# Kernel optimization log

Hardware: AMD Instinct MI355X
Metric: run time of the kernel (lower is better)

The kernel has to match this reference:

```python
"""Hybrid decoder trunk: DEPTH layers of a parallel head-group block (Hymba-style).

Each layer:
  h   = adaLN(RMSNorm(x), c)                      shift/scale from c
  u   = h @ w_in                                  one combined input projection
  mix = concat[ FoX forgetting attention (4 heads x 64),
                multi-scale causal pooling (4 groups x 64, windows 2/4/8/16),
                chunkwise retention (4 heads x 64, multi-scale decay + rotary),
                Conformer conv module (GLU -> causal depthwise k=31 -> LN -> swish; 256 ch) ]
  x   = x + gate1(c) * (mix @ w_out)              one output projection
  x   = x + gate2(c) * SwiGLU(adaLN(RMSNorm(x), c))
Final RMSNorm.

Inputs: x (BATCH, SEQ, D_MODEL) f32, c (BATCH, D_MODEL) f32, positions (BATCH, SEQ) int32,
per-layer parameters stacked along a leading DEPTH axis.
Output: (BATCH, SEQ, D_MODEL).
"""
import jax, jax.numpy as jnp
from jax import lax

D_MODEL = 1024
BATCH = 8
SEQ = 4096
DEPTH = 4

N_MIXERS = 4
GROUP_WIDTH = D_MODEL // N_MIXERS
HEAD_DIM = 64
FOX_HEADS = GROUP_WIDTH // HEAD_DIM
RET_HEADS = GROUP_WIDTH // HEAD_DIM
POOL_WINDOWS = (2, 4, 8, 16)
POOL_GROUPS = len(POOL_WINDOWS)
POOL_GROUP_DIM = GROUP_WIDTH // POOL_GROUPS
CONV_WIDTH = 31
CONV_CH = GROUP_WIDTH
N_IN = 3 * GROUP_WIDTH + FOX_HEADS + GROUP_WIDTH + 4 * GROUP_WIDTH + 2 * CONV_CH
D_FF = ((8 * D_MODEL + 3 * 256 - 1) // (3 * 256)) * 256
Q_BLOCK = 128
RET_CHUNK = 128
ROPE_BASE = 10000.0
EPS = 1e-6


def rmsnorm(x, g):
    xf = x.astype(jnp.float32)
    y = xf * lax.rsqrt(jnp.mean(xf * xf, axis=-1, keepdims=True) + EPS)
    return (y * g.astype(jnp.float32)).astype(x.dtype)


def layernorm(x, g, b):
    xf = x.astype(jnp.float32)
    mu = jnp.mean(xf, axis=-1, keepdims=True)
    var = jnp.mean(jnp.square(xf - mu), axis=-1, keepdims=True)
    y = (xf - mu) * lax.rsqrt(var + EPS)
    return (y * g.astype(jnp.float32) + b.astype(jnp.float32)).astype(x.dtype)


def rope(x, positions):
    half = x.shape[-1] // 2
    inv = ROPE_BASE ** (-jnp.arange(half, dtype=jnp.float32) / half)
    ang = positions.astype(jnp.float32)[..., None] * inv
    cos = jnp.cos(ang)[:, :, None, :]
    sin = jnp.sin(ang)[:, :, None, :]
    x1, x2 = x[..., :half], x[..., half:]
    return jnp.concatenate([x1 * cos - x2 * sin, x1 * sin + x2 * cos], axis=-1).astype(x.dtype)


def fox_attention(q, k, v, f_logit, f_bias):
    B, S, H, Dh = q.shape
    log_f = jax.nn.log_sigmoid((f_logit + f_bias).astype(jnp.float32))
    cum = jnp.cumsum(log_f, axis=1).transpose(0, 2, 1)
    key_pos = jnp.arange(S)
    scale = Dh ** -0.5

    def block(i):
        start = i * Q_BLOCK
        qb = lax.dynamic_slice_in_dim(q, start, Q_BLOCK, axis=1)
        cq = lax.dynamic_slice_in_dim(cum, start, Q_BLOCK, axis=2)
        s = jnp.einsum('bqhd,bkhd->bhqk', qb, k).astype(jnp.float32) * scale
        s = s + cq[..., :, None] - cum[:, :, None, :]
        q_pos = start + jnp.arange(Q_BLOCK)
        causal = key_pos[None, :] <= q_pos[:, None]
        s = jnp.where(causal, s, -jnp.inf)
        p = jax.nn.softmax(s, axis=-1).astype(v.dtype)
        return jnp.einsum('bhqk,bkhd->bqhd', p, v)

    out = lax.map(block, jnp.arange(S // Q_BLOCK))
    return out.transpose(1, 0, 2, 3, 4).reshape(B, S, H * Dh)


def pool_mixer(u, pool_w, pool_scale):
    B, S, _ = u.shape
    ug = u.reshape(B, S, POOL_GROUPS, POOL_GROUP_DIM)
    cs = jnp.cumsum(ug.astype(jnp.float32), axis=1)
    pos = jnp.arange(S)
    means = []
    for gi, w in enumerate(POOL_WINDOWS):
        c_g = cs[:, :, gi]
        shifted = jnp.pad(c_g, ((0, 0), (w, 0), (0, 0)))[:, :S]
        count = jnp.minimum(pos + 1, w).astype(jnp.float32)[None, :, None]
        means.append((c_g - shifted) / count)
    pooled = jnp.stack(means, axis=2)
    delta = (pooled - ug.astype(jnp.float32)).astype(u.dtype)
    mixed = jnp.einsum('bsgc,gcd->bsgd', delta, pool_w).reshape(B, S, GROUP_WIDTH)
    return mixed * pool_scale


def retention(q, k, v, g, positions, gn_g):
    B, S, H, Dh = q.shape
    q = rope(q, positions)
    k = rope(k, positions) * (Dh ** -0.5)
    log_gamma = jnp.log(1.0 - 2.0 ** (-5.0 - jnp.arange(H, dtype=jnp.float32)))
    C = RET_CHUNK
    NC = S // C
    idx = jnp.arange(C, dtype=jnp.float32)
    diff = idx[:, None] - idx[None, :]
    dmask = jnp.where(diff >= 0, jnp.exp(log_gamma[:, None, None] * jnp.maximum(diff, 0.0)), 0.0)
    zeta = jnp.exp(log_gamma[:, None] * (C - 1 - idx))
    xi = jnp.exp(log_gamma[:, None] * (idx + 1))
    chunk_decay = jnp.exp(log_gamma * C)

    qc = q.reshape(B, NC, C, H, Dh)
    kc = k.reshape(B, NC, C, H, Dh)
    vc = v.reshape(B, NC, C, H, Dh)
    intra_s = jnp.einsum('bnqhd,bnkhd->bnhqk', qc, kc) * dmask
    intra = jnp.einsum('bnhqk,bnkhe->bnqhe', intra_s, vc)
    kv = jnp.einsum('bnkhd,hk,bnkhe->bnhde', kc, zeta, vc)

    def step(state, xs):
        q_n, kv_n = xs
        cross = jnp.einsum('bqhd,bhde->bqhe', q_n, state)
        new = (state * chunk_decay[None, :, None, None] + kv_n).astype(state.dtype)
        return new, cross

    state0 = jnp.zeros((B, H, Dh, Dh), dtype=kv.dtype)
    _, cross = lax.scan(step, state0, (qc.transpose(1, 0, 2, 3, 4), kv.transpose(1, 0, 2, 3, 4)))
    cross = cross.transpose(1, 0, 2, 3, 4) * xi.T[None, None, :, :, None]
    o = (intra + cross).reshape(B, S, H, Dh).astype(jnp.float32)
    mu = jnp.mean(o, axis=-1, keepdims=True)
    var = jnp.mean(jnp.square(o - mu), axis=-1, keepdims=True)
    o = (o - mu) * lax.rsqrt(var + EPS) * gn_g.reshape(H, Dh).astype(jnp.float32)
    o = o.reshape(B, S, H * Dh).astype(g.dtype)
    return jax.nn.silu(g) * o


def conformer_conv(u, conv_w, conv_b, ln_g, ln_b):
    a, gate = jnp.split(u, 2, axis=-1)
    h = a * jax.nn.sigmoid(gate)
    h = lax.conv_general_dilated(
        h, conv_w[:, None, :], window_strides=(1,), padding=[(CONV_WIDTH - 1, 0)],
        dimension_numbers=('NWC', 'WIO', 'NWC'), feature_group_count=CONV_CH) + conv_b
    return jax.nn.silu(layernorm(h, ln_g, ln_b))


def setup_inputs(seed: int = 0) -> dict:
    key = jax.random.key(seed)
    ks = jax.random.split(key, 24)
    f32 = jnp.float32
    D, G = D_MODEL, GROUP_WIDTH
    nrm = lambda k, shape, s: jax.random.normal(k, shape, f32) * s
    return {
        "x": jax.random.normal(ks[0], (BATCH, SEQ, D), f32),
        "c": jax.random.normal(ks[1], (BATCH, D), f32),
        "positions": jnp.broadcast_to(jnp.arange(SEQ, dtype=jnp.int32)[None, :], (BATCH, SEQ)),
        "ada_w": nrm(ks[2], (DEPTH, D, 6 * D), 0.5 * D ** -0.5),
        "ada_b": nrm(ks[3], (DEPTH, 6 * D), 0.01),
        "norm_mix_g": 1.0 + nrm(ks[4], (DEPTH, D), 0.1),
        "norm_ffn_g": 1.0 + nrm(ks[5], (DEPTH, D), 0.1),
        "w_in": nrm(ks[6], (DEPTH, D, N_IN), D ** -0.5),
        "fox_fb": jax.random.uniform(ks[7], (DEPTH, FOX_HEADS), f32, 2.0, 5.0),
        "pool_w": nrm(ks[8], (DEPTH, POOL_GROUPS, POOL_GROUP_DIM, POOL_GROUP_DIM), POOL_GROUP_DIM ** -0.5),
        "pool_scale": 1.0 + nrm(ks[9], (DEPTH, G), 0.1),
        "ret_gn_g": 1.0 + nrm(ks[10], (DEPTH, G), 0.1),
        "conv_w": nrm(ks[11], (DEPTH, CONV_WIDTH, CONV_CH), CONV_WIDTH ** -0.5),
        "conv_b": nrm(ks[12], (DEPTH, CONV_CH), 0.01),
        "conv_ln_g": 1.0 + nrm(ks[13], (DEPTH, CONV_CH), 0.1),
        "conv_ln_b": nrm(ks[14], (DEPTH, CONV_CH), 0.01),
        "w_out": nrm(ks[15], (DEPTH, D, D), D ** -0.5),
        "ffn_w1": nrm(ks[16], (DEPTH, D, D_FF), D ** -0.5),
        "ffn_w3": nrm(ks[17], (DEPTH, D, D_FF), D ** -0.5),
        "ffn_w2": nrm(ks[18], (DEPTH, D_FF, D), D_FF ** -0.5),
        "final_g": 1.0 + nrm(ks[19], (D,), 0.1),
    }


def reference(x, c, positions, ada_w, ada_b, norm_mix_g, norm_ffn_g, w_in, fox_fb,
              pool_w, pool_scale, ret_gn_g, conv_w, conv_b, conv_ln_g, conv_ln_b,
              w_out, ffn_w1, ffn_w3, ffn_w2, final_g):
    B, S, _ = x.shape
    G, H, Dh = GROUP_WIDTH, FOX_HEADS, HEAD_DIM
    bounds = [G, 2 * G, 3 * G, 3 * G + H,
              4 * G + H,
              5 * G + H, 6 * G + H, 7 * G + H, 8 * G + H]
    c_act = jax.nn.silu(c)
    for l in range(DEPTH):
        mod = (c_act @ ada_w[l] + ada_b[l])[:, None, :]
        sh1, sc1, g1, sh2, sc2, g2 = jnp.split(mod, 6, axis=-1)

        h = rmsnorm(x, norm_mix_g[l]) * (1.0 + sc1) + sh1
        u = h @ w_in[l]
        fq, fk, fv, ff, pu, rq, rk, rv, rg, cu = jnp.split(u, bounds, axis=-1)
        y_fox = fox_attention(fq.reshape(B, S, H, Dh), fk.reshape(B, S, H, Dh),
                              fv.reshape(B, S, H, Dh), ff, fox_fb[l])
        y_pool = pool_mixer(pu, pool_w[l], pool_scale[l])
        y_ret = retention(rq.reshape(B, S, RET_HEADS, Dh), rk.reshape(B, S, RET_HEADS, Dh),
                          rv.reshape(B, S, RET_HEADS, Dh), rg, positions, ret_gn_g[l])
        y_conv = conformer_conv(cu, conv_w[l], conv_b[l], conv_ln_g[l], conv_ln_b[l])
        mix = jnp.concatenate([y_fox, y_pool, y_ret, y_conv], axis=-1)
        x = x + g1 * (mix @ w_out[l])

        h = rmsnorm(x, norm_ffn_g[l]) * (1.0 + sc2) + sh2
        f = (jax.nn.silu(h @ ffn_w1[l]) * (h @ ffn_w3[l])) @ ffn_w2[l]
        x = x + g2 * f
    return rmsnorm(x, final_g)
```

## Files before the change

kernel.hip:

```cpp
#include <hip/hip_runtime.h>
#include <hip/hip_cooperative_groups.h>
#include <cstdio>
#include <cstdint>
namespace pg8 {
#define PG8_LAS __attribute__((address_space(3)))
typedef unsigned short bf16_t;
typedef short bf16x8 __attribute__((ext_vector_type(8)));
typedef float f32x4 __attribute__((ext_vector_type(4)));
typedef unsigned u32x4 __attribute__((ext_vector_type(4)));
constexpr int BM = 256, BK = 64, HALF = 128, HTB = HALF * BK * 2  , STAGE_BYTES = 8 * HTB, NXCD = 8, WGM = 8;

__host__ __device__ __forceinline__ int lds_byte(int r, int c) { const int st = (r >> 4) * 2 + (c >> 5), rr = r & 15, cc = c & 31, ob = rr * 64 + cc * 2; return st * 1024 + (ob ^ (((ob >> 9) & 1) << 5)); }
__host__ __device__ __forceinline__ void stage_rc(int b, int& R, int& C) { const int st = b / 1024, sb = b % 1024, swz = sb ^ (((sb >> 9) & 1) << 5); R = (st >> 1) * 16 + swz / 64; C = (st & 1) * 32 + (swz % 64) / 2; }
__host__ __device__ __forceinline__ int perm32(int rho) { const int n = rho >> 4, i = rho & 15; return 8 * (i >> 2) + 4 * n + (i & 3); }

struct Unit { int pm, pn; };
struct Gemm { const bf16_t* A; const bf16_t* Bt; int M, N, K; };

struct StaticOrder {
    int nM, nN, nwg, G, c;
    __host__ __device__ void init(int M, int N, int G_, int c_) { nM = M / BM; nN = N / BM; nwg = nM * nN; G = G_; c = c_; }
    __host__ __device__ bool next(int i, Unit& u) const {
        const long L = (long)i * G + c; if (L >= nwg) return false;
        int wgid = (int)L; { const int q = nwg / NXCD, r = nwg % NXCD, xcd = wgid % NXCD, off = wgid / NXCD; wgid = (xcd < r ? xcd * (q + 1) : r * (q + 1) + (xcd - r) * q) + off; }
// ... 416 lines not shown
  __device__ __forceinline__ void a_ready(const AttnUnit&)const{}
  __device__ __forceinline__ void done(const AttnUnit&)const{}
};
template<class Sched,int THRL=8> __device__ __forceinline__ void attn_phase(char*lds,const AttnTensors&T,const Sched&S){
  AttnUnit u;
  for(int i=0;S.next(i,u);++i){ S.a_ready(u); attn_unit<THRL>(u.bh/NHEAD,u.bh%NHEAD,u.qb,T.Q,T.K,T.V,T.O,T.cum+(long)u.bh*SEQ,lds); S.done(u); }
}
#undef SBAR
#undef WAIT_BAR
}
namespace cg = cooperative_groups;
#ifndef PH_PRO
#define PH_PRO 1
#endif
#ifndef PH_NORM
#define PH_NORM 1
#endif
#ifndef PH_GIN
#define PH_GIN 1
#endif
#ifndef PH_POOL
#define PH_POOL 1
#endif
#ifndef PH_CONV
#define PH_CONV 1
#endif
#ifndef PH_RKV
#define PH_RKV 1
#endif
#ifndef PH_ATT
#define PH_ATT 1
#endif
#ifndef PH_RET
#define PH_RET 1
#endif
#ifndef PH_GOUT
#define PH_GOUT 1
#endif
#ifndef PH_GUP
#define PH_GUP 1
#endif
#ifndef PH_GDN
#define PH_GDN 1
#endif
#ifndef REP_NORM
#define REP_NORM 1
#endif
#ifndef REP_C1
#define REP_C1 1
#endif
#ifndef REP_ATT
#define REP_ATT 1
#endif
#ifndef REP_RET
#define REP_RET 1
#endif
#define LAS __attribute__((address_space(3)))
typedef unsigned short bf16;
typedef unsigned v4u __attribute__((ext_vector_type(4)));
typedef unsigned v2u __attribute__((ext_vector_type(2)));
typedef float f32x4 __attribute__((ext_vector_type(4)));
typedef float f32x16 __attribute__((ext_vector_type(16)));
typedef short bf16x8 __attribute__((ext_vector_type(8)));

constexpr int NWAVES = 8, NTHR = 512;
constexpr int BATCH = 8, SEQ = 4096, DMODEL = 1024, MROWS = BATCH * SEQ, DEPTH = 4;
constexpr int NU = 2560, NIN = 2564, DFF = 2816, NH2 = 5632, MODW = 6144;
constexpr float EPS = 1e-6f, LOG2E = 1.4426950408889634f;
constexpr int LDS_BYTES = 147456;

constexpr size_t MiB = 1u << 20;
constexpr size_t WS_MOD = 1 * MiB, WS_CUM = 2 * MiB, WS_FF = 3 * MiB, WS_W = 4 * MiB;
constexpr size_t WOFF_IN = 0, WOFF_OUT = (size_t)NU * 1024, WOFF_13 = WOFF_OUT + 1024 * 1024, WOFF_2 = WOFF_13 + (size_t)NH2 * 1024, W_LAYER = WOFF_2 + (size_t)1024 * DFF;
constexpr size_t WS_H = 98 * MiB, WS_U = 162 * MiB, WS_MIX = 322 * MiB, WS_HID = 162 * MiB, WS_KV = 386 * MiB, WS_VT = 402 * MiB, WS_END = 418 * MiB;
static_assert(WS_W + DEPTH * W_LAYER * 2 <= WS_H, "weights fit");
static_assert(WS_HID + (size_t)MROWS * DFF * 2 <= WS_KV, "hid overlay fits");

#define LDS_WAIT() asm volatile("s_waitcnt lgkmcnt(0)" ::: "memory")
__device__ __forceinline__ unsigned f2bf(float f) { unsigned u = __builtin_bit_cast(unsigned, f); return (u + 0x7fffu + ((u >> 16) & 1u)) >> 16; }
__device__ __forceinline__ unsigned pk2(float lo, float hi) { return f2bf(lo) | (f2bf(hi) << 16); }
__device__ __forceinline__ float bf2f(unsigned b) { return __builtin_bit_cast(float, b << 16); }
__device__ __forceinline__ float bfe(const v4u& v, int e) { return bf2f((v[e >> 1] >> (16 * (e & 1))) & 0xffffu); }
__device__ __forceinline__ float bfe2(const v2u& v, int e) { return bf2f((v[e >> 1] >> (16 * (e & 1))) & 0xffffu); }
__device__ __forceinline__ float wave_sum(float v) {
#pragma unroll
    for (int o = 1; o < 64; o <<= 1) v += __shfl_xor(v, o);
    return v;
}
__device__ __forceinline__ float siluf(float v) { return v * __builtin_amdgcn_rcpf(1.0f + __builtin_amdgcn_exp2f(-LOG2E * v)); }
__device__ __forceinline__ int crow(int r, int hi) { return (r & 3) + 8 * (r >> 2) + 4 * hi; }

__device__ __forceinline__ void transpose_item(const float* W, int ld, int k0, int scol0, bf16* WT, int Kd, int drow0, LAS float* scr, int lane) {
#pragma unroll 8
    for (int i = 0; i < 32; ++i) { const int kk = 2 * i + (lane >> 5); scr[kk * 33 + (lane & 31)] = W[(size_t)(k0 + kk) * ld + scol0 + (lane & 31)]; }
    LDS_WAIT(); asm volatile("" ::: "memory");
    const int c = lane & 7;
#pragma unroll
    for (int j = 0; j < 4; ++j) { const int n = (lane >> 3) + 8 * j; const LAS float* s = scr + (8 * c) * 33 + n;
        v4u o; o.x = pk2(s[0 * 33], s[1 * 33]); o.y = pk2(s[2 * 33], s[3 * 33]); o.z = pk2(s[4 * 33], s[5 * 33]); o.w = pk2(s[6 * 33], s[7 * 33]);
        *(v4u*)(WT + (size_t)(drow0 + n) * Kd + k0 + 8 * c) = o; }
    LDS_WAIT(); asm volatile("" ::: "memory");
}

template <bool FF>
__device__ __forceinline__ void norm_phase(LAS unsigned char* lds, const float* xin, const float* g, const float* msc, const float* msh, bf16* hout, const float* wfcols, float* ffout,
                                           int bx, int G, int tid, int lane, int wave) {
    LAS f32x4* gs4 = (LAS f32x4*)lds; LAS f32x4* sh4 = (LAS f32x4*)(lds + 4096); LAS f32x4* wf4 = (LAS f32x4*)(lds + 8192);
    for (int rb = bx; rb < MROWS / 128; rb += G) {
        const int b = rb / (SEQ / 128);
        if (tid < 256) { const f32x4 gv = ((const f32x4*)g)[tid], scv = ((const f32x4*)(msc + (size_t)b * MODW))[tid]; gs4[tid] = gv * (1.0f + scv); sh4[tid] = ((const f32x4*)(msh + (size_t)b * MODW))[tid]; }
        if (FF) for (int k = tid; k < 1024; k += NTHR) wf4[k] = *(const f32x4*)(wfcols + (size_t)k * NIN);
        __syncthreads();
        f32x4 nv[4];
        { const f32x4* xr0 = (const f32x4*)(xin + (size_t)(rb * 128 + wave * 16) * 1024) + lane;
#pragma unroll
          for (int j = 0; j < 4; ++j) nv[j] = xr0[64 * j]; }
        for (int i = 0; i < 16; ++i) {
            const int row = rb * 128 + wave * 16 + i;
            f32x4 v[4]; float ss = 0.f;
#pragma unroll
            for (int j = 0; j < 4; ++j) { v[j] = nv[j]; ss += (v[j].x * v[j].x + v[j].y * v[j].y) + (v[j].z * v[j].z + v[j].w * v[j].w); }
            if (i < 15) { const f32x4* xr = (const f32x4*)(xin + (size_t)(row + 1) * 1024) + lane;
#pragma unroll
                for (int j = 0; j < 4; ++j) nv[j] = xr[64 * j]; }
            ss = wave_sum(ss);
            const float rstd = 1.0f / sqrtf(ss * (1.0f / 1024.0f) + EPS);
            float f0 = 0.f, f1 = 0.f, f2 = 0.f, f3 = 0.f;
            unsigned long long* o8 = (unsigned long long*)(hout + (size_t)row * 1024) + lane;
#pragma unroll
            for (int j = 0; j < 4; ++j) {
                const f32x4 hv = v[j] * rstd * gs4[lane + 64 * j] + sh4[lane + 64 * j];
                o8[64 * j] = (unsigned long long)pk2(hv.x, hv.y) | ((unsigned long long)pk2(hv.z, hv.w) << 32);
                if (FF) { const int k = 4 * lane + 256 * j; const f32x4 w0 = wf4[k], w1 = wf4[k + 1], w2 = wf4[k + 2], w3 = wf4[k + 3];
                    f0 += hv.x * w0.x + hv.y * w1.x + hv.z * w2.x + hv.w * w3.x; f1 += hv.x * w0.y + hv.y * w1.y + hv.z * w2.y + hv.w * w3.y;
                    f2 += hv.x * w0.z + hv.y * w1.z + hv.z * w2.z + hv.w * w3.z; f3 += hv.x * w0.w + hv.y * w1.w + hv.z * w2.w + hv.w * w3.w; }
            }
            if (FF) { f0 = wave_sum(f0); f1 = wave_sum(f1); f2 = wave_sum(f2); f3 = wave_sum(f3); if (lane == 0) *(f32x4*)(ffout + (size_t)row * 4) = (f32x4){f0, f1, f2, f3}; }
        }
        __syncthreads();
    }
}

__device__ __forceinline__ void cum_scan(LAS unsigned char* lds, const float* ff, const float* fb, float* cumL, int bh, int tid, int lane, int wave) {
    const int b = bh >> 2, h = bh & 3; const float fbh = fb[h];
    float v[8]; float run = 0.f;
#pragma unroll
    for (int i = 0; i < 8; ++i) { const int s = tid * 8 + i; const float z = ff[((size_t)b * SEQ + s) * 4 + h] + fbh;
        const float ls = fminf(z, 0.f) - log1pf(expf(-fabsf(z))); run += ls * LOG2E; v[i] = run; }
    float incl = run;
#pragma unroll
    for (int o = 1; o < 64; o <<= 1) { const float t = __shfl_up(incl, o); if (lane >= o) incl += t; }
    LAS float* wt = (LAS float*)lds;
    if (lane == 63) wt[wave] = incl;
    __syncthreads();
    float off = incl - run;
    for (int ww = 0; ww < wave; ++ww) off += wt[ww];
    float* op = cumL + (size_t)bh * SEQ + tid * 8;
    *(f32x4*)op = (f32x4){v[0] + off, v[1] + off, v[2] + off, v[3] + off}; *(f32x4*)(op + 4) = (f32x4){v[4] + off, v[5] + off, v[6] + off, v[7] + off};
    __syncthreads();
}

constexpr int TP = 146;
__device__ __forceinline__ void pool_unit(LAS unsigned char* lds, const bf16* U, const float* pw, const float* psc, bf16* MIX, int u, int tid) {
    const int b = u >> 5, s0 = (u & 31) * 128;
    LAS bf16* tile = (LAS bf16*)lds;
    for (int task = tid; task < 143 * 32; task += NTHR) {
        const int tt = task >> 5, c8 = task & 31, s = s0 - 15 + tt;
        v4u v = (v4u){0u, 0u, 0u, 0u};
        if (s >= 0) v = *(const v4u*)(U + ((size_t)b * SEQ + s) * NU + 768 + 8 * c8);
#pragma unroll
        for (int e = 0; e < 8; ++e) tile[(8 * c8 + e) * TP + tt] = (bf16)((v[e >> 1] >> (16 * (e & 1))) & 0xffffu);
    }
    __syncthreads();
    {
        const int t = tid & 127, gi = __builtin_amdgcn_readfirstlane(tid >> 7), w = 2 << gi, s = s0 + t;
        const float inv = 1.0f / (float)((s + 1 < w) ? (s + 1) : w);
        float acc[64];
#pragma unroll
        for (int d = 0; d < 64; ++d) acc[d] = 0.f;
        const LAS bf16* base = tile + (gi * 64) * TP + t + 15;
        const float* pwg = pw + gi * 4096;
#pragma unroll 1
        for (int c = 0; c < 64; ++c) {
            const LAS bf16* bc = base + c * TP;
            float sum = 0.f;
            for (int j = 0; j < w; ++j) sum += bf2f(bc[-j]);
            const float dv = sum * inv - bf2f(bc[0]);
#pragma unroll
            for (int d = 0; d < 64; ++d) acc[d] += dv * pwg[c * 64 + d];
        }
        bf16* op = MIX + ((size_t)b * SEQ + s) * 1024 + 256 + gi * 64;
        const float* ps = psc + gi * 64;
#pragma unroll
        for (int q = 0; q < 8; ++q) { v4u o; o.x = pk2(acc[8 * q] * ps[8 * q], acc[8 * q + 1] * ps[8 * q + 1]); o.y = pk2(acc[8 * q + 2] * ps[8 * q + 2], acc[8 * q + 3] * ps[8 * q + 3]);
            o.z = pk2(acc[8 * q + 4] * ps[8 * q + 4], acc[8 * q + 5] * ps[8 * q + 5]); o.w = pk2(acc[8 * q + 6] * ps[8 * q + 6], acc[8 * q + 7] * ps[8 * q + 7]); *(v4u*)(op + 8 * q) = o; }
    }
    __syncthreads();
}

__device__ __forceinline__ void conv_unit(LAS unsigned char* lds, const bf16* U, const float* cw, const float* cb, const float* lng, const float* lnb, bf16* MIX, int u, int tid, int lane, int wave) {
    const int b = u >> 6, s0 = (u & 63) * 64;
    LAS float* hg = (LAS float*)lds;
    for (int task = tid; task < 94 * 32; task += NTHR) {
        const int tt = task >> 5, c8 = task & 31, s = s0 - 30 + tt;
        f32x4 h0 = (f32x4){0.f, 0.f, 0.f, 0.f}, h1 = h0;
        if (s >= 0) { const bf16* ur = U + ((size_t)b * SEQ + s) * NU + 2048 + 8 * c8; const v4u av = *(const v4u*)ur, gv = *(const v4u*)(ur + 256);
#pragma unroll
            for (int e = 0; e < 4; ++e) { h0[e] = bfe(av, e) * __builtin_amdgcn_rcpf(1.0f + __builtin_amdgcn_exp2f(-LOG2E * bfe(gv, e)));
                                          h1[e] = bfe(av, e + 4) * __builtin_amdgcn_rcpf(1.0f + __builtin_amdgcn_exp2f(-LOG2E * bfe(gv, e + 4))); } }
        *(LAS f32x4*)(hg + tt * 256 + 8 * c8) = h0; *(LAS f32x4*)(hg + tt * 256 + 8 * c8 + 4) = h1;
    }
    __syncthreads();
    {
        const int ch = tid & 255, half = tid >> 8;
        float w[31], acc[32];
#pragma unroll
        for (int j = 0; j < 31; ++j) w[j] = cw[j * 256 + ch];
        const float bias = cb[ch];
#pragma unroll
        for (int o = 0; o < 32; ++o) acc[o] = bias;
        const LAS float* hp = hg + (32 * half) * 256 + ch;
#pragma unroll
        for (int j = 0; j < 62; ++j) { const float v = hp[j * 256];
#pragma unroll
            for (int o = 0; o < 32; ++o) if (j - o >= 0 && j - o <= 30) acc[o] += v * w[j - o]; }
        __syncthreads();
#pragma unroll
        for (int o = 0; o < 32; ++o) hg[(32 * half + o) * 256 + ch] = acc[o];
    }
    __syncthreads();
    for (int i = 0; i < 8; ++i) {
        const int tok = wave * 8 + i;
        const f32x4 y = *(const LAS f32x4*)(hg + tok * 256 + 4 * lane);
        const float mean = wave_sum((y.x + y.y) + (y.z + y.w)) * (1.0f / 256.0f);
        const f32x4 d = y - mean;
        const float var = wave_sum((d.x * d.x + d.y * d.y) + (d.z * d.z + d.w * d.w)) * (1.0f / 256.0f);
        const float rstd = 1.0f / sqrtf(var + EPS);
        const f32x4 z = d * rstd * *(const f32x4*)(lng + 4 * lane) + *(const f32x4*)(lnb + 4 * lane);
        v2u o; o.x = pk2(siluf(z.x), siluf(z.y)); o.y = pk2(siluf(z.z), siluf(z.w));
        *(v2u*)(MIX + ((size_t)b * SEQ + s0 + tok) * 1024 + 768 + 4 * lane) = o;
    }
    __syncthreads();
}

constexpr int TJ = 136, TS = 72;
__device__ __forceinline__ void retkv_unit(LAS unsigned char* lds, bf16* U, const int* positions, float* KV, bf16* VT, int u, int tid, int lane, int wave) {
    const int b = u >> 7, n = (u >> 2) & 31, h = u & 3;
    LAS bf16* Kt = (LAS bf16*)lds;
    LAS bf16* Vt = (LAS bf16*)(lds + 64 * TJ * 2);
    const float lg = log2f(1.0f - exp2f(-5.0f - (float)h));
    {
        const int j = tid >> 2, p = tid & 3;
        const size_t row = (size_t)b * SEQ + n * 128 + j;
        bf16* ur = U + row * NU;
        const float pos = (float)positions[row];
        const float gq = exp2f(lg * (float)j), gk = 0.125f * exp2f(-lg * (float)j);
        const v4u q1 = *(const v4u*)(ur + 1024 + 64 * h + 8 * p), q2 = *(const v4u*)(ur + 1024 + 64 * h + 32 + 8 * p);
        const v4u k1 = *(const v4u*)(ur + 1280 + 64 * h + 8 * p), k2 = *(const v4u*)(ur + 1280 + 64 * h + 32 + 8 * p);
        const v4u v1 = *(const v4u*)(ur + 1536 + 64 * h + 8 * p), v2 = *(const v4u*)(ur + 1536 + 64 * h + 32 + 8 * p);
        unsigned qa[8], qb[8], ka[8], kb[8];
#pragma unroll
        for (int ii = 0; ii < 8; ++ii) {
            const int i = 8 * p + ii;
            const float inv = exp2f(-(float)i * (13.287712379549449f / 32.0f));
            const float ang = pos * inv;
            float rev = ang * 0.15915494309189535f; rev -= floorf(rev);
            const float sn = __builtin_amdgcn_sinf(rev), cs = __builtin_amdgcn_cosf(rev);
            const float a = bfe(q1, ii), c = bfe(q2, ii), ak = bfe(k1, ii), ck = bfe(k2, ii);
            qa[ii] = f2bf((a * cs - c * sn) * gq); qb[ii] = f2bf((a * sn + c * cs) * gq);
            ka[ii] = f2bf((ak * cs - ck * sn) * gk); kb[ii] = f2bf((ak * sn + ck * cs) * gk);
            Kt[(8 * p + ii) * TJ + j] = (bf16)ka[ii]; Kt[(32 + 8 * p + ii) * TJ + j] = (bf16)kb[ii];
            Vt[(8 * p + ii) * TJ + j] = (bf16)((v1[ii >> 1] >> (16 * (ii & 1))) & 0xffffu); Vt[(32 + 8 * p + ii) * TJ + j] = (bf16)((v2[ii >> 1] >> (16 * (ii & 1))) & 0xffffu);
        }
        *(v4u*)(ur + 1024 + 64 * h + 8 * p) = (v4u){qa[0] | (qa[1] << 16), qa[2] | (qa[3] << 16), qa[4] | (qa[5] << 16), qa[6] | (qa[7] << 16)};
        *(v4u*)(ur + 1024 + 64 * h + 32 + 8 * p) = (v4u){qb[0] | (qb[1] << 16), qb[2] | (qb[3] << 16), qb[4] | (qb[5] << 16), qb[6] | (qb[7] << 16)};
        *(v4u*)(ur + 1280 + 64 * h + 8 * p) = (v4u){ka[0] | (ka[1] << 16), ka[2] | (ka[3] << 16), ka[4] | (ka[5] << 16), ka[6] | (ka[7] << 16)};
        *(v4u*)(ur + 1280 + 64 * h + 32 + 8 * p) = (v4u){kb[0] | (kb[1] << 16), kb[2] | (kb[3] << 16), kb[4] | (kb[5] << 16), kb[6] | (kb[7] << 16)};
    }
    __syncthreads();
    if (wave < 4) {
        const int db = wave >> 1, eb = wave & 1, r32 = lane & 31, hi = lane >> 5;
        f32x16 acc;
#pragma unroll
        for (int r = 0; r < 16; ++r) acc[r] = 0.f;
#pragma unroll
        for (int ks = 0; ks < 8; ++ks) {
            const bf16x8 A = *(const LAS bf16x8*)(Kt + (32 * db + r32) * TJ + 16 * ks + 8 * hi);
            const bf16x8 B = *(const LAS bf16x8*)(Vt + (32 * eb + r32) * TJ + 16 * ks + 8 * hi);
            acc = __builtin_amdgcn_mfma_f32_32x32x16_bf16(A, B, acc, 0, 0, 0);
        }
        const float g127 = exp2f(lg * 127.0f);
        float* kvp = KV + (size_t)u * 4096;
#pragma unroll
        for (int r = 0; r < 16; ++r) kvp[(32 * db + crow(r, hi)) * 64 + 32 * eb + r32] = acc[r] * g127;
    }
    for (int p = tid; p < 1024; p += NTHR) { const int e = p >> 4, jc = p & 15; *(v4u*)(VT + (size_t)u * 8192 + e * 128 + 8 * jc) = *(const LAS v4u*)(Vt + e * TJ + 8 * jc); }
    __syncthreads();
}

__device__ __forceinline__ void retout_pair(LAS unsigned char* lds, const bf16* U, const float* KV, const bf16* VT, const float* gn, bf16* MIX, int up, int tid, int lane, int wave) {
    const int half = wave >> 2, w4 = wave & 3, t256 = tid & 255;
    const int u = up * 2 + half; const int b = u >> 7, n = (u >> 2) & 31, h = u & 3;
    LAS bf16* St = (LAS bf16*)(lds + half * (64 * TS * 2));
    const float lg = log2f(1.0f - exp2f(-5.0f - (float)h));
    {
        const float decay = exp2f(lg * 128.0f), gam = exp2f(lg);
        const int d = t256 >> 2, e0 = (t256 & 3) * 16;
        f32x4 s[4];
#pragma unroll
        for (int q = 0; q < 4; ++q) s[q] = (f32x4){0.f, 0.f, 0.f, 0.f};
        const float* kvb = KV + ((size_t)(b * 32) * 4 + h) * 4096 + d * 64 + e0;
        int m = 0;
        for (; m + 4 <= n; m += 4) { f32x4 t[4][4];
#pragma unroll
            for (int mm = 0; mm < 4; ++mm) { const f32x4* p = (const f32x4*)(kvb + (size_t)(m + mm) * 4 * 4096);
#pragma unroll
                for (int q = 0; q < 4; ++q) t[mm][q] = p[q]; }
#pragma unroll
            for (int mm = 0; mm < 4; ++mm)
#pragma unroll
                for (int q = 0; q < 4; ++q) s[q] = s[q] * decay + t[mm][q]; }
        for (; m < n; ++m) { const f32x4* p = (const f32x4*)(kvb + (size_t)m * 4 * 4096);
#pragma unroll
            for (int q = 0; q < 4; ++q) s[q] = s[q] * decay + p[q]; }
#pragma unroll
        for (int q = 0; q < 4; ++q)
#pragma unroll
            for (int c = 0; c < 4; ++c) St[(e0 + 4 * q + c) * TS + d] = (bf16)f2bf(s[q][c] * gam);
    }
    __syncthreads();
    {
        const int ib = w4, r32 = lane & 31, hi = lane >> 5;
        const size_t row0 = (size_t)b * SEQ + n * 128;
        const bf16* qp = U + (row0 + 32 * ib + r32) * NU + 1024 + 64 * h + 8 * hi;
        bf16x8 qf[4];
#pragma unroll
        for (int d0 = 0; d0 < 4; ++d0) qf[d0] = *(const bf16x8*)(qp + 16 * d0);
        f32x16 o[2];
#pragma unroll
        for (int r = 0; r < 16; ++r) { o[0][r] = 0.f; o[1][r] = 0.f; }
#pragma unroll
        for (int d0 = 0; d0 < 4; ++d0)
#pragma unroll
            for (int eb = 0; eb < 2; ++eb) { const bf16x8 A = *(const LAS bf16x8*)(St + (32 * eb + r32) * TS + 16 * d0 + 8 * hi); o[eb] = __builtin_amdgcn_mfma_f32_32x32x16_bf16(A, qf[d0], o[eb], 0, 0, 0); }
        const bf16* vtb = VT + (size_t)u * 8192;
        for (int jb = 0; jb <= ib; ++jb) {
            const bf16* kp = U + (row0 + 32 * jb + r32) * NU + 1280 + 64 * h + 8 * hi;
            f32x16 st;
#pragma unroll
            for (int r = 0; r < 16; ++r) st[r] = 0.f;
#pragma unroll
            for (int d0 = 0; d0 < 4; ++d0) st = __builtin_amdgcn_mfma_f32_32x32x16_bf16(*(const bf16x8*)(kp + 16 * d0), qf[d0], st, 0, 0, 0);
            if (jb == ib) {
#pragma unroll
                for (int r = 0; r < 16; ++r) if (crow(r, hi) > r32) st[r] = 0.f;
            }
#pragma unroll
            for (int k = 0; k < 2; ++k) {
                v4u pbw; pbw.x = pk2(st[8 * k], st[8 * k + 1]); pbw.y = pk2(st[8 * k + 2], st[8 * k + 3]); pbw.z = pk2(st[8 * k + 4], st[8 * k + 5]); pbw.w = pk2(st[8 * k + 6], st[8 * k + 7]);
                const bf16x8 pb = __builtin_bit_cast(bf16x8, pbw);
#pragma unroll
                for (int eb = 0; eb < 2; ++eb) {
                    const bf16* vp = vtb + (32 * eb + r32) * 128 + 32 * jb + 16 * k + 4 * hi;
                    const v2u lo = *(const v2u*)vp, hh = *(const v2u*)(vp + 8);
                    const bf16x8 A = __builtin_bit_cast(bf16x8, (v4u){lo.x, lo.y, hh.x, hh.y});
                    o[eb] = __builtin_amdgcn_mfma_f32_32x32x16_bf16(A, pb, o[eb], 0, 0, 0);
                }
            }
        }
        float sum = 0.f;
#pragma unroll
        for (int r = 0; r < 16; ++r) sum += o[0][r] + o[1][r];
        sum += __shfl_xor(sum, 32);
        const float mu = sum * (1.0f / 64.0f);
        float var = 0.f;
#pragma unroll
        for (int r = 0; r < 16; ++r) { const float d0 = o[0][r] - mu, d1 = o[1][r] - mu; var += d0 * d0 + d1 * d1; }
        var += __shfl_xor(var, 32);
        const float rstd = 1.0f / sqrtf(var * (1.0f / 64.0f) + EPS);
        const size_t tok = row0 + 32 * ib + r32;
        const bf16* gp = U + tok * NU + 1792 + 64 * h;
        bf16* op = MIX + tok * 1024 + 512 + 64 * h;
#pragma unroll
        for (int eb = 0; eb < 2; ++eb)
#pragma unroll
            for (int g4 = 0; g4 < 4; ++g4) {
                const int e = 32 * eb + 8 * g4 + 4 * hi;
                const v2u gw = *(const v2u*)(gp + e); const f32x4 gg = *(const f32x4*)(gn + 64 * h + e);
                float y[4];
#pragma unroll
                for (int c = 0; c < 4; ++c) y[c] = siluf(bfe2(gw, c)) * ((o[eb][4 * g4 + c] - mu) * rstd * gg[c]);
                v2u ov; ov.x = pk2(y[0], y[1]); ov.y = pk2(y[2], y[3]);
                *(v2u*)(op + e) = ov;
            }
    }
    __syncthreads();
}

struct Args { const void* in[21]; float* out; unsigned char* ws; };
__global__ void __launch_bounds__(NTHR, 2) fwd_kernel(Args a) {
    extern __shared__ __attribute__((aligned(16))) unsigned char lds_raw[];
    cg::grid_group grid = cg::this_grid();
    LAS unsigned char* lds = (LAS unsigned char*)lds_raw;
    int tid = threadIdx.x, lane = tid & 63, wave = __builtin_amdgcn_readfirstlane(tid >> 6);
    const int G = gridDim.x; int bx = blockIdx.x;
    int vcu = (G % 8 == 0) ? (bx % 8) * (G / 8) + bx / 8 : bx;
#define RELAUNDER() do { tid = threadIdx.x; asm volatile("" : "+v"(tid)); lane = tid & 63; wave = __builtin_amdgcn_readfirstlane(tid >> 6); bx = blockIdx.x; asm volatile("" : "+s"(bx)); vcu = (G % 8 == 0) ? (bx % 8) * (G / 8) + bx / 8 : bx; } while (0)
    const float* xin = (const float*)a.in[0]; const float* cin = (const float*)a.in[1]; const int* positions = (const int*)a.in[2];
    const float* ada_w = (const float*)a.in[3]; const float* ada_b = (const float*)a.in[4];
    const float* norm_mix_g = (const float*)a.in[5]; const float* norm_ffn_g = (const float*)a.in[6];
    const float* w_in = (const float*)a.in[7]; const float* fox_fb = (const float*)a.in[8];
    const float* pool_w = (const float*)a.in[9]; const float* pool_scale = (const float*)a.in[10]; const float* ret_gn_g = (const float*)a.in[11];
    const float* conv_w = (const float*)a.in[12]; const float* conv_b = (const float*)a.in[13]; const float* conv_ln_g = (const float*)a.in[14]; const float* conv_ln_b = (const float*)a.in[15];
    const float* w_out = (const float*)a.in[16]; const float* ffn_w1 = (const float*)a.in[17]; const float* ffn_w3 = (const float*)a.in[18]; const float* ffn_w2 = (const float*)a.in[19];
    const float* final_g = (const float*)a.in[20];
    float* out = a.out; unsigned char* ws = a.ws;
    float* mod = (float*)(ws + WS_MOD); float* cumL = (float*)(ws + WS_CUM); float* ffb = (float*)(ws + WS_FF);
    bf16* WB = (bf16*)(ws + WS_W); bf16* H = (bf16*)(ws + WS_H); bf16* U = (bf16*)(ws + WS_U); bf16* MIX = (bf16*)(ws + WS_MIX); bf16* HID = (bf16*)(ws + WS_HID);
    float* KV = (float*)(ws + WS_KV); bf16* VT = (bf16*)(ws + WS_VT);

    if (PH_PRO) {
        LAS float* scr = (LAS float*)(lds + wave * 16384);
        const int gw = bx * NWAVES + wave, NGW = G * NWAVES;
        for (int it = gw; it < DEPTH * 6016; it += NGW) {
            const int l = it / 6016; int r = it - l * 6016;
            bf16* wl = WB + (size_t)l * W_LAYER;
            if (r < 1280) { const int kb = r / 80, n0 = 32 * (r % 80); transpose_item(w_in + (size_t)l * 1024 * NIN, NIN, 64 * kb, n0 + (n0 >= 768 ? 4 : 0), wl + WOFF_IN, 1024, n0, scr, lane); continue; } r -= 1280;
            if (r < 512) { const int kb = r / 32, n0 = 32 * (r % 32); transpose_item(w_out + (size_t)l * 1024 * 1024, 1024, 64 * kb, n0, wl + WOFF_OUT, 1024, n0, scr, lane); continue; } r -= 512;
            if (r < 1408) { const int kb = r / 88, n0 = 32 * (r % 88); transpose_item(ffn_w1 + (size_t)l * 1024 * DFF, DFF, 64 * kb, n0, wl + WOFF_13, 1024, (n0 / 128) * 256 + (n0 % 128), scr, lane); continue; } r -= 1408;
            if (r < 1408) { const int kb = r / 88, n0 = 32 * (r % 88); transpose_item(ffn_w3 + (size_t)l * 1024 * DFF, DFF, 64 * kb, n0, wl + WOFF_13, 1024, (n0 / 128) * 256 + 128 + (n0 % 128), scr, lane); continue; } r -= 1408;
            { const int kb = r / 32, n0 = 32 * (r % 32); transpose_item(ffn_w2 + (size_t)l * DFF * 1024, 1024, 64 * kb, n0, wl + WOFF_2, DFF, n0, scr, lane); }
        }
    }
    __syncthreads();
    if (PH_PRO) {
        LAS float* cact = (LAS float*)lds;
        LAS float* part = (LAS float*)(lds + 32768);
        for (int i = tid; i < BATCH * 1024; i += NTHR) { const float v = cin[i]; cact[i] = v / (1.0f + expf(-v)); }
        __syncthreads();
        for (int ch = bx; ch < DEPTH * 96; ch += G) {
            const int l = ch / 96, n0 = (ch % 96) * 64;
            const float* wp = ada_w + ((size_t)l * 1024 + wave * 128) * MODW + n0 + lane;
            float acc[8];
#pragma unroll
            for (int b = 0; b < 8; ++b) acc[b] = 0.f;
#pragma unroll 4
            for (int k = 0; k < 128; k += 4) {
                const float w0 = wp[(size_t)k * MODW], w1 = wp[(size_t)(k + 1) * MODW], w2 = wp[(size_t)(k + 2) * MODW], w3 = wp[(size_t)(k + 3) * MODW];
#pragma unroll
                for (int b = 0; b < 8; ++b) { const f32x4 cv = *(const LAS f32x4*)(cact + b * 1024 + wave * 128 + k); acc[b] += (cv.x * w0 + cv.y * w1) + (cv.z * w2 + cv.w * w3); }
            }
#pragma unroll
            for (int b = 0; b < 8; ++b) part[(wave * 8 + b) * 64 + lane] = acc[b];
            __syncthreads();
            { float s = ada_b[(size_t)l * MODW + n0 + lane];
#pragma unroll
              for (int ww = 0; ww < 8; ++ww) s += part[(ww * 8 + wave) * 64 + lane];
              mod[((size_t)l * 8 + wave) * MODW + n0 + lane] = s; }
            __syncthreads();
        }
    }
    grid.sync(); RELAUNDER();

    for (int l = 0; l < DEPTH; ++l) {
        const float* modl = mod + (size_t)l * 8 * MODW;
        bf16* wl = WB + (size_t)l * W_LAYER;
        const float* xcur = (l == 0) ? xin : out;
        for (int rp = 0; rp < REP_NORM; ++rp) norm_phase<true>(lds, xcur, norm_mix_g + l * 1024, modl + 1024, modl, H, w_in + (size_t)l * 1024 * NIN + 768, ffb, bx, G, tid, lane, wave);
        grid.sync(); RELAUNDER();
        if (PH_GIN) {
            if (bx < 32) cum_scan(lds, ffb, fox_fb + l * 4, cumL, bx, tid, lane, wave);
            __syncthreads();
            pg8::Gemm g{H, wl + WOFF_IN, MROWS, NU, 1024}; pg8::StaticOrder S; S.init(MROWS, NU, G, bx);
            pg8::EpiU E{U, NU, attn_body::C2};
            pg8::gemm_phase<pg8::EpiU, pg8::StaticOrder, true, true>(lds, g, S, E);
        }
        grid.sync(); RELAUNDER();
        for (int rp = 0; rp < REP_C1; ++rp) for (int u = vcu; u < 256; u += G) pool_unit(lds, U, pool_w + (size_t)l * 4 * 4096, pool_scale + l * 256, MIX, u, tid);
        RELAUNDER();
        for (int rp = 0; rp < REP_C1; ++rp) for (int u = vcu; u < 512; u += G) conv_unit(lds, U, conv_w + (size_t)l * 31 * 256, conv_b + l * 256, conv_ln_g + l * 256, conv_ln_b + l * 256, MIX, u, tid, lane, wave);
        RELAUNDER();
        if (PH_RKV) for (int u = vcu; u < 1024; u += G) retkv_unit(lds, U, positions, KV, VT, u, tid, lane, wave);
        grid.sync(); RELAUNDER();
        for (int rp = 0; rp < REP_ATT; ++rp) {
            const attn_body::AttnTensors AT{(const attn_body::bf16*)U, (const attn_body::bf16*)(U + 256), (const attn_body::bf16*)(U + 512), (attn_body::bf16*)MIX, cumL};
            const attn_body::StaticOrder S(G, bx);
            attn_body::attn_phase<attn_body::StaticOrder>((char*)lds_raw, AT, S);
        }
        __syncthreads(); RELAUNDER();
        for (int rp = 0; rp < REP_RET; ++rp) for (int up = vcu; up < 512; up += G) retout_pair(lds, U, KV, VT, ret_gn_g + l * 256, MIX, up, tid, lane, wave);
        grid.sync(); RELAUNDER();
        if (PH_GOUT) {
            pg8::Gemm g{MIX, wl + WOFF_OUT, MROWS, 1024, 1024}; pg8::StaticOrder S; S.init(MROWS, 1024, G, bx);
            pg8::EpiRes E{xcur, out, modl + 2048};
            pg8::gemm_phase<pg8::EpiRes, pg8::StaticOrder, true, true>(lds, g, S, E);
        }
        grid.sync(); RELAUNDER();
        for (int rp = 0; rp < REP_NORM; ++rp) norm_phase<false>(lds, out, norm_ffn_g + l * 1024, modl + 4096, modl + 3072, H, nullptr, nullptr, bx, G, tid, lane, wave);
        grid.sync(); RELAUNDER();
        if (PH_GUP) {
            pg8::Gemm g{H, wl + WOFF_13, MROWS, NH2, 1024}; pg8::StaticOrder S; S.init(MROWS, NH2, G, bx);
            pg8::EpiSwiGLU E{HID, DFF};
            pg8::gemm_phase<pg8::EpiSwiGLU, pg8::StaticOrder, true, true>(lds, g, S, E);
        }
        grid.sync(); RELAUNDER();
        if (PH_GDN) {
            pg8::Gemm g{HID, wl + WOFF_2, MROWS, 1024, DFF}; pg8::StaticOrder S; S.init(MROWS, 1024, G, bx);
            pg8::EpiRes E{out, out, modl + 5120};
            pg8::gemm_phase<pg8::EpiRes, pg8::StaticOrder, true, true>(lds, g, S, E);
        }
        grid.sync(); RELAUNDER();
    }
    {
        const int gw = bx * NWAVES + wave, NGW = G * NWAVES;
        for (int row = gw; row < MROWS; row += NGW) {
            f32x4* xr = (f32x4*)(out + (size_t)row * 1024) + lane;
            f32x4 v[4]; float ss = 0.f;
#pragma unroll
            for (int j = 0; j < 4; ++j) { v[j] = xr[64 * j]; ss += (v[j].x * v[j].x + v[j].y * v[j].y) + (v[j].z * v[j].z + v[j].w * v[j].w); }
            ss = wave_sum(ss);
            const float rstd = 1.0f / sqrtf(ss * (1.0f / 1024.0f) + EPS);
#pragma unroll
            for (int j = 0; j < 4; ++j) xr[64 * j] = v[j] * rstd * ((const f32x4*)final_g)[lane + 64 * j];
        }
    }
}

extern "C" void kernel_launch(void* const* d_in, const int* in_sizes, int n_in, void* d_out, int out_size, void* d_ws, size_t ws_size, hipStream_t stream) {
    static int grid = 0;
    if (grid == 0) {
        if (n_in != 21 || out_size != MROWS * 1024 || ws_size < WS_END) { fprintf(stderr, "kernel_launch: unexpected shapes: n_in %d out %d ws %zu (need %zu)\n", n_in, out_size, ws_size, (size_t)WS_END); grid = -1; return; }
        int dev = 0, cus = 0, per_cu = 0;
        hipGetDevice(&dev); hipDeviceGetAttribute(&cus, hipDeviceAttributeMultiprocessorCount, dev);
        if (hipFuncSetAttribute((const void*)fwd_kernel, hipFuncAttributeMaxDynamicSharedMemorySize, LDS_BYTES) != hipSuccess) { fprintf(stderr, "kernel_launch: hipFuncSetAttribute failed\n"); grid = -1; return; }
        if (hipOccupancyMaxActiveBlocksPerMultiprocessor(&per_cu, (const void*)fwd_kernel, NTHR, LDS_BYTES) != hipSuccess || per_cu < 1) { fprintf(stderr, "kernel_launch: occupancy query says %d\n", per_cu); per_cu = 1; }
        (void)hipGetLastError();
        grid = cus;
        if (grid != 256) fprintf(stderr, "kernel_launch: %d CUs; the attention deal assumes 256\n", grid);
    }
    if (grid < 0) return;
    Args a{};
    for (int i = 0; i < 21; ++i) a.in[i] = d_in[i];
    a.out = (float*)d_out; a.ws = (unsigned char*)d_ws;
    void* args[] = {&a};
    hipError_t e = hipLaunchCooperativeKernel((const void*)fwd_kernel, dim3(grid), dim3(NTHR), args, LDS_BYTES, stream);
    if (e != hipSuccess) fprintf(stderr, "kernel_launch: cooperative launch failed: %s (grid %d)\n", hipGetErrorString(e), grid);
}
```

Measured before the change: 5.739 ms.

## Fold pool projection into w_in, segment retention state scan, DPP wave reduction

The per-group pooling linear map (pool_w times pool_scale) is folded into the pooling columns of the input projection weights during weight preparation, because pooling is linear and commutes with the channel mix. The pool phase therefore only computes the windowed-mean-minus-current in registers with a ring buffer, with no LDS tile and no 64x64 matvec per token. Retention output now processes 4 consecutive chunks per workgroup, reusing one prefix-state scan instead of rescanning the KV history for every chunk pair. wave_sum uses DPP row ops plus readlane instead of shuffles. Risks are extra rounding from the prefolded bf16 weights and more LDS used for four state tiles.

```diff
diff --git a/kernel.hip b/kernel.hip
--- a/kernel.hip
+++ b/kernel.hip
@@ -522,10 +522,12 @@
 __device__ __forceinline__ float bf2f(unsigned b) { return __builtin_bit_cast(float, b << 16); }
 __device__ __forceinline__ float bfe(const v4u& v, int e) { return bf2f((v[e >> 1] >> (16 * (e & 1))) & 0xffffu); }
 __device__ __forceinline__ float bfe2(const v2u& v, int e) { return bf2f((v[e >> 1] >> (16 * (e & 1))) & 0xffffu); }
+template <int CTRL> __device__ __forceinline__ float dppf(float v) { return __builtin_bit_cast(float, __builtin_amdgcn_update_dpp(0, __builtin_bit_cast(int, v), CTRL, 0xF, 0xF, false)); }
 __device__ __forceinline__ float wave_sum(float v) {
-#pragma unroll
-    for (int o = 1; o < 64; o <<= 1) v += __shfl_xor(v, o);
-    return v;
+    v += dppf<0xB1>(v); v += dppf<0x4E>(v); v += dppf<0x141>(v); v += dppf<0x140>(v);
+    const int iv = __builtin_bit_cast(int, v);
+    return (__builtin_bit_cast(float, __builtin_amdgcn_readlane(iv, 0)) + __builtin_bit_cast(float, __builtin_amdgcn_readlane(iv, 16))) +
+           (__builtin_bit_cast(float, __builtin_amdgcn_readlane(iv, 32)) + __builtin_bit_cast(float, __builtin_amdgcn_readlane(iv, 48)));
 }
 __device__ __forceinline__ float siluf(float v) { return v * __builtin_amdgcn_rcpf(1.0f + __builtin_amdgcn_exp2f(-LOG2E * v)); }
 __device__ __forceinline__ int crow(int r, int hi) { return (r & 3) + 8 * (r >> 2) + 4 * hi; }
@@ -600,42 +602,50 @@
     __syncthreads();
 }
 
-constexpr int TP = 146;
-__device__ __forceinline__ void pool_unit(LAS unsigned char* lds, const bf16* U, const float* pw, const float* psc, bf16* MIX, int u, int tid) {
-    const int b = u >> 5, s0 = (u & 31) * 128;
-    LAS bf16* tile = (LAS bf16*)lds;
-    for (int task = tid; task < 143 * 32; task += NTHR) {
-        const int tt = task >> 5, c8 = task & 31, s = s0 - 15 + tt;
-        v4u v = (v4u){0u, 0u, 0u, 0u};
-        if (s >= 0) v = *(const v4u*)(U + ((size_t)b * SEQ + s) * NU + 768 + 8 * c8);
-#pragma unroll
-        for (int e = 0; e < 8; ++e) tile[(8 * c8 + e) * TP + tt] = (bf16)((v[e >> 1] >> (16 * (e & 1))) & 0xffffu);
-    }
-    __syncthreads();
-    {
-        const int t = tid & 127, gi = __builtin_amdgcn_readfirstlane(tid >> 7), w = 2 << gi, s = s0 + t;
-        const float inv = 1.0f / (float)((s + 1 < w) ? (s + 1) : w);
-        float acc[64];
-#pragma unroll
-        for (int d = 0; d < 64; ++d) acc[d] = 0.f;
-        const LAS bf16* base = tile + (gi * 64) * TP + t + 15;
-        const float* pwg = pw + gi * 4096;
-#pragma unroll 1
-        for (int c = 0; c < 64; ++c) {
-            const LAS bf16* bc = base + c * TP;
-            float sum = 0.f;
-            for (int j = 0; j < w; ++j) sum += bf2f(bc[-j]);
-            const float dv = sum * inv - bf2f(bc[0]);
-#pragma unroll
-            for (int d = 0; d < 64; ++d) acc[d] += dv * pwg[c * 64 + d];
-        }
-        bf16* op = MIX + ((size_t)b * SEQ + s) * 1024 + 256 + gi * 64;
-        const float* ps = psc + gi * 64;
-#pragma unroll
-        for (int q = 0; q < 8; ++q) { v4u o; o.x = pk2(acc[8 * q] * ps[8 * q], acc[8 * q + 1] * ps[8 * q + 1]); o.y = pk2(acc[8 * q + 2] * ps[8 * q + 2], acc[8 * q + 3] * ps[8 * q + 3]);
-            o.z = pk2(acc[8 * q + 4] * ps[8 * q + 4], acc[8 * q + 5] * ps[8 * q + 5]); o.w = pk2(acc[8 * q + 6] * ps[8 * q + 6], acc[8 * q + 7] * ps[8 * q + 7]); *(v4u*)(op + 8 * q) = o; }
-    }
-    __syncthreads();
+template <int W>
+__device__ __forceinline__ void pool_body(const bf16* yb, bf16* ob, int sfirst) {
+    float ring[W];
+#pragma unroll
+    for (int j = 0; j < W - 1; ++j) { const int s = sfirst - (W - 1) + j; ring[j] = (s >= 0) ? bf2f(yb[(long)(j - (W - 1)) * NU]) : 0.f; }
+    ring[W - 1] = 0.f;
+#pragma unroll
+    for (int t = 0; t < 64; ++t) {
+        const float v = bf2f(yb[(long)t * NU]);
+        ring[(t + W - 1) % W] = v;
+        float sum = ring[0];
+#pragma unroll
+        for (int j = 1; j < W; ++j) sum += ring[j];
+        const int s = sfirst + t;
+        const float inv = (s + 1 < W) ? 1.0f / (float)(s + 1) : 1.0f / (float)W;
+        ob[(long)t * 1024] = (bf16)f2bf(sum * inv - v);
+    }
+}
+__device__ __forceinline__ void pool_unit(const bf16* U, bf16* MIX, int u, int tid) {
+    const int b = u >> 5, s0 = (u & 31) * 128 + 64 * (tid >> 8), ch = tid & 255;
+    const int gi = __builtin_amdgcn_readfirstlane((tid >> 6) & 3);
+    const bf16* yb = U + ((size_t)b * SEQ + s0) * NU + 768 + ch;
+    bf16* ob = MIX + ((size_t)b * SEQ + s0) * 1024 + 256 + ch;
+    if (gi == 0) pool_body<2>(yb, ob, s0); else if (gi == 1) pool_body<4>(yb, ob, s0); else if (gi == 2) pool_body<8>(yb, ob, s0); else pool_body<16>(yb, ob, s0);
+}
+__device__ __forceinline__ void poolfold_item(const float* Win, const float* pw, const float* psc, int k0, int n0, bf16* WT, LAS float* scr, int lane) {
+    const int gi = (n0 - 768) >> 6, d = ((n0 - 768) & 63) + (lane & 31);
+    float pc[64];
+    { const float sc = psc[gi * 64 + d];
+#pragma unroll
+      for (int c = 0; c < 64; ++c) pc[c] = pw[(gi * 64 + c) * 64 + d] * sc; }
+    for (int i = 0; i < 32; ++i) { const int kk = 2 * i + (lane >> 5);
+        const f32x4* wr = (const f32x4*)(Win + (size_t)(k0 + kk) * NIN + 772 + 64 * gi);
+        float acc = 0.f;
+#pragma unroll
+        for (int c4 = 0; c4 < 16; ++c4) { const f32x4 wv = wr[c4]; acc += (wv.x * pc[4 * c4] + wv.y * pc[4 * c4 + 1]) + (wv.z * pc[4 * c4 + 2] + wv.w * pc[4 * c4 + 3]); }
+        scr[kk * 33 + (lane & 31)] = acc; }
+    LDS_WAIT(); asm volatile("" ::: "memory");
+    const int c = lane & 7;
+#pragma unroll
+    for (int j = 0; j < 4; ++j) { const int n = (lane >> 3) + 8 * j; const LAS float* sp = scr + (8 * c) * 33 + n;
+        v4u o; o.x = pk2(sp[0 * 33], sp[1 * 33]); o.y = pk2(sp[2 * 33], sp[3 * 33]); o.z = pk2(sp[4 * 33], sp[5 * 33]); o.w = pk2(sp[6 * 33], sp[7 * 33]);
+        *(v4u*)(WT + (size_t)(n0 + n) * 1024 + k0 + 8 * c) = o; }
+    LDS_WAIT(); asm volatile("" ::: "memory");
 }
 
 __device__ __forceinline__ void conv_unit(LAS unsigned char* lds, const bf16* U, const float* cw, const float* cb, const float* lng, const float* lnb, bf16* MIX, int u, int tid, int lane, int wave) {
@@ -738,39 +748,36 @@
     __syncthreads();
 }
 
-__device__ __forceinline__ void retout_pair(LAS unsigned char* lds, const bf16* U, const float* KV, const bf16* VT, const float* gn, bf16* MIX, int up, int tid, int lane, int wave) {
-    const int half = wave >> 2, w4 = wave & 3, t256 = tid & 255;
-    const int u = up * 2 + half; const int b = u >> 7, n = (u >> 2) & 31, h = u & 3;
-    LAS bf16* St = (LAS bf16*)(lds + half * (64 * TS * 2));
+__device__ __forceinline__ void retout_seg(LAS unsigned char* lds, const bf16* U, const float* KV, const bf16* VT, const float* gn, bf16* MIX, int wg, int tid, int lane, int wave) {
+    const int b = wg >> 5, h = (wg >> 3) & 3, seg = wg & 7, n0 = 4 * seg;
     const float lg = log2f(1.0f - exp2f(-5.0f - (float)h));
     {
         const float decay = exp2f(lg * 128.0f), gam = exp2f(lg);
-        const int d = t256 >> 2, e0 = (t256 & 3) * 16;
-        f32x4 s[4];
-#pragma unroll
-        for (int q = 0; q < 4; ++q) s[q] = (f32x4){0.f, 0.f, 0.f, 0.f};
+        const int d = tid >> 3, e0 = (tid & 7) * 8;
+        f32x4 s0 = (f32x4){0.f, 0.f, 0.f, 0.f}, s1 = s0;
         const float* kvb = KV + ((size_t)(b * 32) * 4 + h) * 4096 + d * 64 + e0;
-        int m = 0;
-        for (; m + 4 <= n; m += 4) { f32x4 t[4][4];
-#pragma unroll
-            for (int mm = 0; mm < 4; ++mm) { const f32x4* p = (const f32x4*)(kvb + (size_t)(m + mm) * 4 * 4096);
-#pragma unroll
-                for (int q = 0; q < 4; ++q) t[mm][q] = p[q]; }
-#pragma unroll
-            for (int mm = 0; mm < 4; ++mm)
-#pragma unroll
-                for (int q = 0; q < 4; ++q) s[q] = s[q] * decay + t[mm][q]; }
-        for (; m < n; ++m) { const f32x4* p = (const f32x4*)(kvb + (size_t)m * 4 * 4096);
-#pragma unroll
-            for (int q = 0; q < 4; ++q) s[q] = s[q] * decay + p[q]; }
-#pragma unroll
-        for (int q = 0; q < 4; ++q)
-#pragma unroll
-            for (int c = 0; c < 4; ++c) St[(e0 + 4 * q + c) * TS + d] = (bf16)f2bf(s[q][c] * gam);
+        for (int m = 0; m < n0; m += 4) { f32x4 t[4][2];
+#pragma unroll
+            for (int mm = 0; mm < 4; ++mm) { const f32x4* p = (const f32x4*)(kvb + (size_t)(m + mm) * 4 * 4096); t[mm][0] = p[0]; t[mm][1] = p[1]; }
+#pragma unroll
+            for (int mm = 0; mm < 4; ++mm) { s0 = s0 * decay + t[mm][0]; s1 = s1 * decay + t[mm][1]; } }
+        f32x4 t[3][2];
+#pragma unroll
+        for (int c = 0; c < 3; ++c) { const f32x4* p = (const f32x4*)(kvb + (size_t)(n0 + c) * 4 * 4096); t[c][0] = p[0]; t[c][1] = p[1]; }
+#pragma unroll
+        for (int c = 0; c < 4; ++c) {
+            LAS bf16* St = (LAS bf16*)(lds + c * (64 * TS * 2));
+#pragma unroll
+            for (int q = 0; q < 4; ++q) { St[(e0 + q) * TS + d] = (bf16)f2bf(s0[q] * gam); St[(e0 + 4 + q) * TS + d] = (bf16)f2bf(s1[q] * gam); }
+            if (c < 3) { s0 = s0 * decay + t[c][0]; s1 = s1 * decay + t[c][1]; }
+        }
     }
     __syncthreads();
-    {
-        const int ib = w4, r32 = lane & 31, hi = lane >> 5;
+    const int half = wave >> 2, ib = wave & 3, r32 = lane & 31, hi = lane >> 5;
+#pragma unroll 1
+    for (int pr = 0; pr < 2; ++pr) {
+        const int n = n0 + 2 * pr + half, u = (b * 32 + n) * 4 + h;
+        const LAS bf16* St = (const LAS bf16*)(lds + (2 * pr + half) * (64 * TS * 2));
         const size_t row0 = (size_t)b * SEQ + n * 128;
         const bf16* qp = U + (row0 + 32 * ib + r32) * NU + 1024 + 64 * h + 8 * hi;
         bf16x8 qf[4];
@@ -865,7 +872,9 @@
         for (int it = gw; it < DEPTH * 6016; it += NGW) {
             const int l = it / 6016; int r = it - l * 6016;
             bf16* wl = WB + (size_t)l * W_LAYER;
-            if (r < 1280) { const int kb = r / 80, n0 = 32 * (r % 80); transpose_item(w_in + (size_t)l * 1024 * NIN, NIN, 64 * kb, n0 + (n0 >= 768 ? 4 : 0), wl + WOFF_IN, 1024, n0, scr, lane); continue; } r -= 1280;
+            if (r < 1280) { const int kb = r / 80, n0 = 32 * (r % 80);
+                if (n0 >= 768 && n0 < 1024) { poolfold_item(w_in + (size_t)l * 1024 * NIN, pool_w + (size_t)l * 4 * 4096, pool_scale + l * 256, 64 * kb, n0, wl + WOFF_IN, scr, lane); continue; }
+                transpose_item(w_in + (size_t)l * 1024 * NIN, NIN, 64 * kb, n0 + (n0 >= 768 ? 4 : 0), wl + WOFF_IN, 1024, n0, scr, lane); continue; } r -= 1280;
             if (r < 512) { const int kb = r / 32, n0 = 32 * (r % 32); transpose_item(w_out + (size_t)l * 1024 * 1024, 1024, 64 * kb, n0, wl + WOFF_OUT, 1024, n0, scr, lane); continue; } r -= 512;
             if (r < 1408) { const int kb = r / 88, n0 = 32 * (r % 88); transpose_item(ffn_w1 + (size_t)l * 1024 * DFF, DFF, 64 * kb, n0, wl + WOFF_13, 1024, (n0 / 128) * 256 + (n0 % 128), scr, lane); continue; } r -= 1408;
             if (r < 1408) { const int kb = r / 88, n0 = 32 * (r % 88); transpose_item(ffn_w3 + (size_t)l * 1024 * DFF, DFF, 64 * kb, n0, wl + WOFF_13, 1024, (n0 / 128) * 256 + 128 + (n0 % 128), scr, lane); continue; } r -= 1408;
@@ -916,7 +925,7 @@
             pg8::gemm_phase<pg8::EpiU, pg8::StaticOrder, true, true>(lds, g, S, E);
         }
         grid.sync(); RELAUNDER();
-        for (int rp = 0; rp < REP_C1; ++rp) for (int u = vcu; u < 256; u += G) pool_unit(lds, U, pool_w + (size_t)l * 4 * 4096, pool_scale + l * 256, MIX, u, tid);
+        for (int rp = 0; rp < REP_C1; ++rp) for (int u = vcu; u < 256; u += G) pool_unit(U, MIX, u, tid);
         RELAUNDER();
         for (int rp = 0; rp < REP_C1; ++rp) for (int u = vcu; u < 512; u += G) conv_unit(lds, U, conv_w + (size_t)l * 31 * 256, conv_b + l * 256, conv_ln_g + l * 256, conv_ln_b + l * 256, MIX, u, tid, lane, wave);
         RELAUNDER();
@@ -928,7 +937,7 @@
             attn_body::attn_phase<attn_body::StaticOrder>((char*)lds_raw, AT, S);
         }
         __syncthreads(); RELAUNDER();
-        for (int rp = 0; rp < REP_RET; ++rp) for (int up = vcu; up < 512; up += G) retout_pair(lds, U, KV, VT, ret_gn_g + l * 256, MIX, up, tid, lane, wave);
+        for (int rp = 0; rp < REP_RET; ++rp) for (int wg = vcu; wg < 256; wg += G) retout_seg(lds, U, KV, VT, ret_gn_g + l * 256, MIX, wg, tid, lane, wave);
         grid.sync(); RELAUNDER();
         if (PH_GOUT) {
             pg8::Gemm g{MIX, wl + WOFF_OUT, MROWS, 1024, 1024}; pg8::StaticOrder S; S.init(MROWS, 1024, G, bx);
```

Result: faster. 5.282 ms (-8.0%).
